# Kernel tuning notes

Hardware: AMD Instinct MI355X
Metric: run time of the kernel (lower is better)

The kernel has to match this reference:

```python
import math
import jax
import jax.numpy as jnp
from jax import lax
import numpy as np

D_MODEL = 2048
BATCH = 2
SEQ = 8192
DEPTH = 2

F32 = jnp.float32
HEAD_DIM = 64
GROUP_WIDTH = D_MODEL // 4
D_MIX = 4 * GROUP_WIDTH
CONV_WIDTH = 3
RWKV_HEADS = GROUP_WIDTH // HEAD_DIM
RWKV_DECAY_RANK = 96
RWKV_A_RANK = 96
RWKV_GATE_RANK = 128
RWKV_GN_EPS = 64e-5
ATT_HEADS = GROUP_WIDTH // HEAD_DIM
ATT_KV_HEADS = max(1, ATT_HEADS // 4)
WINDOW = 128
ATT_BLOCK = 128
N_BUCKETS = 32
NEG_INF = -1e30
S5_CH = 16
S5_GROUPS = GROUP_WIDTH // S5_CH
S5_STATE = 64
N_EXPERT_GROUPS = 4
EXPERTS_PER_GROUP = 8
N_EXPERTS = N_EXPERT_GROUPS * EXPERTS_PER_GROUP
TOP_K = 2
D_EXPERT = D_MODEL // 4
MOE_BLOCK = 128
ALPHA = (2 * DEPTH) ** 0.25
BETA = (8 * DEPTH) ** -0.25
LN_EPS = 1e-5
RW_OFF = 3 * GROUP_WIDTH
RW_COLS = 3 * GROUP_WIDTH + RWKV_DECAY_RANK + RWKV_A_RANK + RWKV_GATE_RANK
ATT_OFF = RW_OFF + RW_COLS
ATT_Q = ATT_HEADS * HEAD_DIM
ATT_KV = ATT_KV_HEADS * HEAD_DIM
S5_OFF = ATT_OFF + ATT_Q + 2 * ATT_KV
N_IN = S5_OFF + GROUP_WIDTH


def layer_norm(x, gain=None, bias=None, eps=LN_EPS):
    x32 = x.astype(F32)
    mean = jnp.mean(x32, axis=-1, keepdims=True)
    var = jnp.mean(jnp.square(x32 - mean), axis=-1, keepdims=True)
    y = (x32 - mean) * lax.rsqrt(var + eps)
    if gain is not None:
        y = y * gain.astype(F32) + bias.astype(F32)
    return y


def ada_input(x, shift, scale):
    return (layer_norm(x) * (1.0 + scale[:, None, :]) + shift[:, None, :]).astype(x.dtype)


def short_conv_mixer(b_gate, c_gate, h, conv_w):
    z = c_gate * h
    z = lax.conv_general_dilated(z, conv_w[:, None, :].astype(z.dtype), window_strides=(1,),
                                 padding=[(CONV_WIDTH - 1, 0)],
                                 dimension_numbers=('NWC', 'WIO', 'NWC'),
                                 feature_group_count=z.shape[-1])
    return b_gate * z


def wkv7_scan(r, decay, k, v, a_vec, b_vec):
    Bsz, _, H, N = r.shape

    def step(state, inp):
        r_t, w_t, k_t, v_t, a_t, b_t = inp
        sa = jnp.einsum('bhvk,bhk->bhv', state, a_t)
        state = (state * w_t[:, :, None, :] + v_t[..., :, None] * k_t[..., None, :]
                 + sa[..., :, None] * b_t[..., None, :])
        return state, jnp.einsum('bhvk,bhk->bhv', state, r_t)

    xs = tuple(jnp.swapaxes(t, 0, 1) for t in (r, decay, k, v, a_vec, b_vec))
    _, ys = lax.scan(step, jnp.zeros((Bsz, H, N, N), F32), xs)
    return jnp.swapaxes(ys, 0, 1)


def rwkv7_mixer(cols, mu, w0, w2, a0, a2, g2, k_k, k_a, r_k, gn_g, gn_b):
    Bsz, S, _ = cols.shape
    G = GROUP_WIDTH
    p = cols.astype(F32)
    p_prev = jnp.pad(p, ((0, 0), (1, 0), (0, 0)))[:, :-1]
    p = p + (p_prev - p) * mu.astype(F32)
    r, k, v = p[..., :G], p[..., G:2 * G], p[..., 2 * G:3 * G]
    o = 3 * G
    w_lo = p[..., o:o + RWKV_DECAY_RANK]
    o += RWKV_DECAY_RANK
    a_lo = p[..., o:o + RWKV_A_RANK]
    o += RWKV_A_RANK
    g_lo = p[..., o:o + RWKV_GATE_RANK]
    w = -jax.nn.softplus(-(w0 + jnp.tanh(w_lo) @ w2)) - 0.5
    decay = jnp.exp(-jnp.exp(w))
    a = jax.nn.sigmoid(a0 + a_lo @ a2)
    g = jax.nn.sigmoid(g_lo) @ g2

    def heads(t):
        return t.reshape(Bsz, S, RWKV_HEADS, HEAD_DIM)

    kk = heads(k * k_k)
    kk = kk / jnp.maximum(jnp.sqrt(jnp.sum(kk * kk, axis=-1, keepdims=True)), 1e-12)
    k = k * (1.0 + (a - 1.0) * k_a)
    rh, kh, vh = heads(r), heads(k), heads(v)
    y = wkv7_scan(rh, heads(decay), kh, vh, -kk, kk * heads(a))
    mean = jnp.mean(y, axis=-1, keepdims=True)
    var = jnp.mean(jnp.square(y - mean), axis=-1, keepdims=True)
    y = ((y - mean) * lax.rsqrt(var + RWKV_GN_EPS)).reshape(Bsz, S, G) * gn_g + gn_b
    bonus = jnp.sum(rh * kh * r_k, axis=-1, keepdims=True) * vh
    return (y + bonus.reshape(Bsz, S, G)) * g


def t5_bucket(rel):
    n = jnp.maximum(rel, 0)
    max_exact = N_BUCKETS // 2
    n_f = jnp.maximum(n, 1).astype(F32)
    large = max_exact + (jnp.log(n_f / max_exact) / math.log(WINDOW / max_exact)
                         * (N_BUCKETS - max_exact)).astype(jnp.int32)
    return jnp.where(n < max_exact, n, jnp.minimum(large, N_BUCKETS - 1))


def swa_sink_attention(q, k, v, sinks, rel_bias):
    Bsz, S, _ = q.shape
    nb = S // ATT_BLOCK
    rep = ATT_HEADS // ATT_KV_HEADS
    qb = q.astype(F32).reshape(Bsz, nb, ATT_BLOCK, ATT_KV_HEADS, rep, HEAD_DIM)

    def with_prev(t):
        t = t.astype(F32).reshape(Bsz, nb, ATT_BLOCK, ATT_KV_HEADS, HEAD_DIM)
        prev = jnp.concatenate([jnp.zeros_like(t[:, :1]), t[:, :-1]], axis=1)
        return jnp.concatenate([prev, t], axis=2)

    kw, vw = with_prev(k), with_prev(v)
    scores = jnp.einsum('bnqgrd,bnkgd->bngrqk', qb, kw) * (HEAD_DIM ** -0.5)
    qi = jnp.arange(ATT_BLOCK)[:, None]
    kj = jnp.arange(2 * ATT_BLOCK)[None, :]
    rel = qi + ATT_BLOCK - kj
    bias = rel_bias.astype(F32)[t5_bucket(rel)]
    bias = jnp.transpose(bias, (2, 0, 1)).reshape(ATT_KV_HEADS, rep, ATT_BLOCK, 2 * ATT_BLOCK)
    key_pos = jnp.arange(nb)[:, None] * ATT_BLOCK + kj - ATT_BLOCK
    valid = ((rel >= 0) & (rel < WINDOW))[None] & (key_pos >= 0)[:, None, :]
    scores = jnp.where(valid[None, :, None, None], scores + bias, NEG_INF)
    sink = jnp.broadcast_to(sinks.astype(F32).reshape(1, 1, ATT_KV_HEADS, rep, 1, 1),
                            scores.shape[:-1] + (1,))
    probs = jax.nn.softmax(jnp.concatenate([scores, sink], axis=-1), axis=-1)[..., :-1]
    out = jnp.einsum('bngrqk,bnkgd->bnqgrd', probs, vw)
    return out.reshape(Bsz, S, ATT_Q)


def s5_mixer(u, lam_re, lam_im, log_dt, b_re, b_im, c_re, c_im, d_skip, glu_w, glu_b):
    Bsz, S, _ = u.shape
    u32 = u.astype(F32).reshape(Bsz, S, S5_GROUPS, S5_CH)
    lr, li = lam_re.astype(F32), lam_im.astype(F32)
    delta = jnp.exp(log_dt.astype(F32))[:, None]
    mag = jnp.exp(lr * delta)
    ab_re, ab_im = mag * jnp.cos(li * delta), mag * jnp.sin(li * delta)
    den = lr * lr + li * li
    z_re = ((ab_re - 1.0) * lr + ab_im * li) / den
    z_im = (ab_im * lr - (ab_re - 1.0) * li) / den
    br, bi = b_re.astype(F32), b_im.astype(F32)
    bb_re = z_re[..., None] * br - z_im[..., None] * bi
    bb_im = z_re[..., None] * bi + z_im[..., None] * br
    bu_re = jnp.einsum('gpc,bsgc->bsgp', bb_re, u32)
    bu_im = jnp.einsum('gpc,bsgc->bsgp', bb_im, u32)
    a_re = jnp.broadcast_to(ab_re, (1, S) + ab_re.shape)
    a_im = jnp.broadcast_to(ab_im, (1, S) + ab_im.shape)

    def combine(e1, e2):
        a1r, a1i, b1r, b1i = e1
        a2r, a2i, b2r, b2i = e2
        return (a2r * a1r - a2i * a1i, a2r * a1i + a2i * a1r,
                a2r * b1r - a2i * b1i + b2r, a2r * b1i + a2i * b1r + b2i)

    _, _, xr, xi = lax.associative_scan(combine, (a_re, a_im, bu_re, bu_im), axis=1)
    y = (jnp.einsum('gcp,bsgp->bsgc', c_re.astype(F32), xr)
         - jnp.einsum('gcp,bsgp->bsgc', c_im.astype(F32), xi)
         + d_skip.astype(F32) * u32)
    y = jax.nn.gelu(y.reshape(Bsz, S, GROUP_WIDTH))
    return y * jax.nn.sigmoid(y @ glu_w.astype(F32) + glu_b.astype(F32))


def hierarchical_moe(h, wg, bg, we, be, w1, w3, w2):
    Bsz, S, D = h.shape
    T = Bsz * S
    ht = h.reshape(T, D)
    h32 = ht.astype(F32)
    g_probs = jax.nn.softmax(h32 @ wg.astype(F32) + bg.astype(F32), axis=-1)
    g_val, g_idx = lax.top_k(g_probs, 1)
    e_logits = (h32 @ we.astype(F32) + be.astype(F32)).reshape(T, N_EXPERT_GROUPS, EXPERTS_PER_GROUP)
    e_logits = jnp.take_along_axis(e_logits, g_idx[:, :, None], axis=1)[:, 0]
    e_val, e_idx = lax.top_k(e_logits, TOP_K)
    weights = jax.nn.softmax(e_val, axis=-1) * g_val
    expert_id = g_idx * EXPERTS_PER_GROUP + e_idx
    n_assign = T * TOP_K
    n_rows = ((n_assign + N_EXPERTS * (MOE_BLOCK - 1) + MOE_BLOCK - 1) // MOE_BLOCK) * MOE_BLOCK
    n_blocks = n_rows // MOE_BLOCK
    flat_e = expert_id.reshape(n_assign)
    flat_tok = jnp.repeat(jnp.arange(T, dtype=jnp.int32), TOP_K)
    order = jnp.argsort(flat_e)
    se, stok, sw = flat_e[order], flat_tok[order], weights.reshape(n_assign)[order]
    counts = jnp.bincount(flat_e, length=N_EXPERTS)
    padded = ((counts + MOE_BLOCK - 1) // MOE_BLOCK) * MOE_BLOCK
    pad_end = jnp.cumsum(padded)
    pad_start = pad_end - padded
    raw_start = jnp.cumsum(counts) - counts
    dest = pad_start[se] + (jnp.arange(n_assign) - raw_start[se])
    row_tok = jnp.zeros((n_rows,), jnp.int32).at[dest].set(stok)
    block_expert = jnp.minimum(
        jnp.searchsorted(pad_end, jnp.arange(n_blocks) * MOE_BLOCK, side='right'), N_EXPERTS - 1)
    xb = ht[row_tok].reshape(n_blocks, MOE_BLOCK, D)

    def expert_block(args):
        xblk, e = args
        return (jax.nn.silu(xblk @ w1[e]) * (xblk @ w3[e])) @ w2[e]

    yr = lax.map(expert_block, (xb, block_expert)).reshape(n_rows, D)
    ya = yr[dest].astype(F32) * sw[:, None]
    return jax.ops.segment_sum(ya, stok, num_segments=T).reshape(Bsz, S, D)


def setup_inputs(seed: int = 0) -> dict:
    key = jax.random.key(seed)
    keys = jax.random.split(key, 48)
    counter = [0]

    def nxt():
        k = keys[counter[0]]
        counter[0] += 1
        return k

    def nrm(shape, scale):
        return jax.random.normal(nxt(), shape, F32) * scale

    def unif(shape, lo, hi):
        return jax.random.uniform(nxt(), shape, F32, lo, hi)

    L, D, G = DEPTH, D_MODEL, GROUP_WIDTH
    col_scale = np.ones((N_IN,), np.float32)
# ... rest of the reference not shown
```

## Files before the change

kernel.hip:

```cpp
#include <hip/hip_runtime.h>
#include <cstdio>
#include <cstdint>
namespace pg8 {
#define PG8_LAS __attribute__((address_space(3)))
typedef unsigned short bf16_t;
typedef short bf16x8 __attribute__((ext_vector_type(8)));
typedef float f32x4 __attribute__((ext_vector_type(4)));
typedef unsigned u32x4 __attribute__((ext_vector_type(4)));
constexpr int BM = 256, BK = 64, HALF = 128, HTB = HALF * BK * 2  , STAGE_BYTES = 8 * HTB, NXCD = 8, WGM = 8;

__host__ __device__ __forceinline__ int lds_byte(int r, int c) { const int st = (r >> 4) * 2 + (c >> 5), rr = r & 15, cc = c & 31, ob = rr * 64 + cc * 2; return st * 1024 + (ob ^ (((ob >> 9) & 1) << 5)); }
__host__ __device__ __forceinline__ void stage_rc(int b, int& R, int& C) { const int st = b / 1024, sb = b % 1024, swz = sb ^ (((sb >> 9) & 1) << 5); R = (st >> 1) * 16 + swz / 64; C = (st & 1) * 32 + (swz % 64) / 2; }
__host__ __device__ __forceinline__ int perm32(int rho) { const int n = rho >> 4, i = rho & 15; return 8 * (i >> 2) + 4 * n + (i & 3); }


struct Unit { int pm, pn, po; };
struct Gemm { const bf16_t* A; const bf16_t* Bt; int K; };

struct StaticOrder {
    int nM, nN, nwg, G, c;
    __device__ void init(int M, int N, int G_, int c_) { nM = M / BM; nN = N / BM; nwg = nM * nN; G = G_; c = c_; }
    __device__ bool next(int i, Unit& u) const {
        const long L = (long)i * G + c; if (L >= nwg) return false;
        int wgid = (int)L; { const int q = nwg / NXCD, r = nwg % NXCD, xcd = wgid % NXCD, off = wgid / NXCD; wgid = (xcd < r ? xcd * (q + 1) : r * (q + 1) + (xcd - r) * q) + off; }
        const int nig = WGM * nN, gid = wgid / nig, fm = gid * WGM, gsz = (nM - fm) < WGM ? (nM - fm) : WGM;
        u.pm = fm + ((wgid % nig) % gsz); u.pn = (wgid % nig) / gsz; u.po = u.pn; return true;
    }
    __device__ __forceinline__ void a_ready(const Unit&) const {}
    __device__ __forceinline__ void done(const Unit&) const {}
};
struct GroupedOrder {
    int ntiles, npn, G, c; const int* tile_e;
    __device__ bool next(int i, Unit& u) const {
        const int L = i * G + c; if (L >= ntiles * npn) return false;
        const int t = L / npn, pn = L % npn; u.pm = t; u.po = pn; u.pn = tile_e[t] * npn + pn; return true;
    }
    __device__ __forceinline__ void a_ready(const Unit&) const {}
    __device__ __forceinline__ void done(const Unit&) const {}
};
__device__ __forceinline__ unsigned cvt_pk_bf16(float lo, float hi) { unsigned r; asm volatile("v_cvt_pk_bf16_f32 %0, %1, %2" : "=v"(r) : "v"(lo), "v"(hi)); return r; }
template <class Epi, class Sched, bool ALIGN_EPI = false, bool SP2 = false>
__device__ __forceinline__ void gemm_phase(PG8_LAS unsigned char* lds, const Gemm g, const Sched& S, const Epi& E) {
    int tid_ = threadIdx.x; asm volatile("" : "+v"(tid_));
    const int tid = tid_, wid = __builtin_amdgcn_readfirstlane(tid >> 6), lane = tid & 63, wr = wid >> 2, wc = wid & 3, fr = lane & 15, fq = lane >> 4;
    const int K = g.K, nt = K / BK;
    unsigned voffA[2], voffB[2];
#pragma unroll
    for (int i = 0; i < 2; ++i) { int R, C; stage_rc(tid * 16 + i * 8192, R, C); const int Rb = Epi::PERM ? ((R & ~31) + perm32(R & 31)) : R;
        voffA[i] = (unsigned)(R * K + C) * 2u; voffB[i] = (unsigned)(Rb * K + C) * 2u; }
    const size_t kstep = (size_t)(BK * 2);
    const size_t hstep = (size_t)HALF * K * 2;
    const size_t tstep = 2 * hstep;
    const unsigned ldsw = (unsigned)wid * 1024u;
    const int aoff = lds_byte(wr * 64 + fr, fq * 8), boff = lds_byte(wc * 32 + fr, fq * 8);
#define PG8_SA(b, h) (((b) * 2 + (h)) * HTB)
// ... 166 lines not shown
#define GAS __attribute__((address_space(1)))
#define LAS __attribute__((address_space(3)))
#define DI __device__ __forceinline__
typedef unsigned short bf16;
typedef unsigned v4u __attribute__((ext_vector_type(4)));
typedef unsigned v2u __attribute__((ext_vector_type(2)));
typedef float f32x4 __attribute__((ext_vector_type(4)));
typedef float f32x2 __attribute__((ext_vector_type(2)));
typedef int i32x2 __attribute__((ext_vector_type(2)));
typedef short bf16x8 __attribute__((ext_vector_type(8)));
typedef GAS unsigned gu32;
#define RLX_AGENT __ATOMIC_RELAXED, __HIP_MEMORY_SCOPE_AGENT
#define LDS_WAIT() asm volatile("s_waitcnt lgkmcnt(0)" ::: "memory")
#define VM_WAIT() asm volatile("s_waitcnt vmcnt(0)" ::: "memory")
using pg8::cvt_pk_bf16;
DI float bf_lo(unsigned u) { return __builtin_bit_cast(float, u << 16); }
DI float bf_hi(unsigned u) { return __builtin_bit_cast(float, u & 0xffff0000u); }
DI float bf1(bf16 b) { return __builtin_bit_cast(float, (unsigned)b << 16); }
DI float sigmoidf_(float x) { return 1.f / (1.f + __expf(-x)); }
DI float siluf_(float x) { return x / (1.f + __expf(-x)); }
DI float tanhf_(float x) { const float e = __expf(-2.f * fabsf(x)); const float t = (1.f - e) / (1.f + e); return x < 0.f ? -t : t; }
DI float gelu_tanh(float x) { const float u = 0.7978845608028654f * (x + 0.044715f * x * x * x); return 0.5f * x * (1.f + tanhf_(u)); }
template <int CTRL> DI float dppf(float x) { return __builtin_bit_cast(float, __builtin_amdgcn_update_dpp(0, __builtin_bit_cast(int, x), CTRL, 0xF, 0xF, true)); }
DI float allsum16(float x) { x += dppf<0xB1>(x); x += dppf<0x4E>(x); x += dppf<0x141>(x); x += dppf<0x140>(x); return x; }
DI float rdlane(float x, int l) { return __builtin_bit_cast(float, __builtin_amdgcn_readlane(__builtin_bit_cast(int, x), l)); }
DI float wave_sum(float v) { v = allsum16(v); return (rdlane(v, 0) + rdlane(v, 16)) + (rdlane(v, 32) + rdlane(v, 48)); }
DI bf16x8 as_frag(v4u v) { return __builtin_bit_cast(bf16x8, v); }
#define MFMA16(a, b, c) __builtin_amdgcn_mfma_f32_16x16x32_bf16((a), (b), (c), 0, 0, 0)

#define XB_TMO      128
#define XB_XCNT(j)  (256  + 64 * (j))
#define XB_XSUB(j)  (1280 + 64 * (j))
#define XB_XGEN(j)  (2304 + 64 * (j))
#define XB_TOP      3328
#define XB_TOPGEN   3392
#define XCD_BAR_WORDS 3456
// ... 405 lines not shown
        for (int s = 0; s < 3; ++s) { float v[8]; const int c = 1536 + 32 * s + 8 * fq; lerp8(pc + c, pp + c, hp, mu + c, v);
            v4u o; o.x = cvt_pk_bf16(tanhf_(v[0]), tanhf_(v[1])); o.y = cvt_pk_bf16(tanhf_(v[2]), tanhf_(v[3])); o.z = cvt_pk_bf16(tanhf_(v[4]), tanhf_(v[5])); o.w = cvt_pk_bf16(tanhf_(v[6]), tanhf_(v[7])); fw[s] = as_frag(o); }
#pragma unroll
        for (int s = 0; s < 3; ++s) { float v[8]; const int c = 1632 + 32 * s + 8 * fq; lerp8(pc + c, pp + c, hp, mu + c, v);
            v4u o; o.x = cvt_pk_bf16(v[0], v[1]); o.y = cvt_pk_bf16(v[2], v[3]); o.z = cvt_pk_bf16(v[4], v[5]); o.w = cvt_pk_bf16(v[6], v[7]); fa[s] = as_frag(o); }
#pragma unroll
        for (int s = 0; s < 4; ++s) { float v[8]; const int c = 1728 + 32 * s + 8 * fq; lerp8(pc + c, pp + c, hp, mu + c, v);
            v4u o; o.x = cvt_pk_bf16(sigmoidf_(v[0]), sigmoidf_(v[1])); o.y = cvt_pk_bf16(sigmoidf_(v[2]), sigmoidf_(v[3])); o.z = cvt_pk_bf16(sigmoidf_(v[4]), sigmoidf_(v[5])); o.w = cvt_pk_bf16(sigmoidf_(v[6]), sigmoidf_(v[7])); fg[s] = as_frag(o); }
        float ss = 0.f;
#pragma unroll
        for (int nt = 0; nt < 4; ++nt) { const int c = 64 * h + 16 * nt + 4 * fq; float k4[4]; lerp4(pc + 512 + c, pp + 512 + c, hp, mu + 512 + c, k4);
            const f32x4 kkw = *(const GAS f32x4*)(A->in[I_KK] + l * GW + c);
#pragma unroll
            for (int i = 0; i < 4; ++i) { const float kq = k4[i] * kkw[i]; ss += kq * kq; } }
        ss += __shfl_xor(ss, 16); ss += __shfl_xor(ss, 32);
        const float inv = 1.f / fmaxf(sqrtf(ss), 1e-12f);
        float br = 0.f, kr = 0.f, rkr = 0.f;
#pragma unroll 1
        for (int nt = 0; nt < 4; ++nt) { const int cb = 64 * h + 16 * nt, nrow = cb + fr;
            f32x4 aw = {0.f, 0.f, 0.f, 0.f}, ac = aw, ag = aw;
#pragma unroll
            for (int s = 0; s < 3; ++s) { aw = MFMA16(as_frag(*(const GAS v4u*)(L0 + nrow * 96 + 32 * s + 8 * fq)), fw[s], aw); ac = MFMA16(as_frag(*(const GAS v4u*)(L1 + nrow * 96 + 32 * s + 8 * fq)), fa[s], ac); }
#pragma unroll
            for (int s = 0; s < 4; ++s) ag = MFMA16(as_frag(*(const GAS v4u*)(L2 + nrow * 128 + 32 * s + 8 * fq)), fg[s], ag);
            const int c = cb + 4 * fq;
            float r4[4], k4[4], v4[4]; lerp4(pc + c, pp + c, hp, mu + c, r4); lerp4(pc + 512 + c, pp + 512 + c, hp, mu + 512 + c, k4); lerp4(pc + 1024 + c, pp + 1024 + c, hp, mu + 1024 + c, v4);
            const f32x4 w0 = *(const GAS f32x4*)(A->in[I_W0] + l * GW + c), a0 = *(const GAS f32x4*)(A->in[I_A0] + l * GW + c), kkw = *(const GAS f32x4*)(A->in[I_KK] + l * GW + c), kaw = *(const GAS f32x4*)(A->in[I_KA] + l * GW + c),
                        rkw = *(const GAS f32x4*)(A->in[I_RK] + l * GW + c);
            f32x4 o_wr, o_kp, o_de, o_v, o_g, o_al, o_be;
#pragma unroll
            for (int i = 0; i < 4; ++i) {
                const float x = -(w0[i] + aw[i]);
                const float sp = (x > 20.f) ? x : log1pf(__expf(x));
                const float wv = -sp - 0.5f, de = __expf(-__expf(wv));
                const float a = sigmoidf_(a0[i] + ac[i]);
                const float kn = k4[i] * kkw[i] * inv, be = kn * a;
                const float kpv = k4[i] * (1.f + (a - 1.f) * kaw[i]);
                o_al[i] = -kn; o_be[i] = be; o_de[i] = de; o_wr[i] = de * r4[i]; o_kp[i] = kpv; o_v[i] = v4[i]; o_g[i] = ag[i];
                br += be * r4[i]; kr += kpv * r4[i]; rkr += r4[i] * kpv * rkw[i]; }
            const size_t o = (size_t)t * GW + c;
            *(GAS f32x4*)(RW + 1 * RWB + o) = o_de;
#define RW_ST16(k_, v_) *(GAS v2u*)((bf16*)(RW + (k_) * RWB) + o) = (v2u){cvt_pk_bf16((v_)[0], (v_)[1]), cvt_pk_bf16((v_)[2], (v_)[3])}
            RW_ST16(0, o_al); RW_ST16(2, o_wr); RW_ST16(3, o_kp); RW_ST16(4, o_be); RW_ST16(5, o_v); RW_ST16(6, o_g); }
#undef RW_ST16
        br += __shfl_xor(br, 16); br += __shfl_xor(br, 32); kr += __shfl_xor(kr, 16); kr += __shfl_xor(kr, 32); rkr += __shfl_xor(rkr, 16); rkr += __shfl_xor(rkr, 32);
        if (fq == 0) SC[(size_t)t * 8 + h] = (f32x4){br, kr, rkr, 0.f};
    }
}

template <bool FINAL>
DI void s5_pass(KArgs A, const Frame& F, int l, int blk0, int nblk) {
    const bf16* P = (const bf16*)(A->ws + WS_P); const unsigned char* sc = A->ws + ws_s5c(l);
    f32x2* E = (f32x2*)(A->ws + WS_S5E); const f32x2* X0 = (const f32x2*)(A->ws + WS_S5X); bf16* YS = (bf16*)(A->ws + WS_YS);
    const int lane = F.lane, fr = lane & 15, fq = lane >> 4;
    const int gw = (F.blk - blk0) * NWAVES + F.wave, NGW = nblk * NWAVES;
    constexpr int XP = 272;
    LAS unsigned char* xs = F.lds + RING_OFF + F.wave * (32 * XP);
// ... 35 lines not shown
                    const float y0 = gelu_tanh(acc[0] + dk.x * bf_lo(uq.x)), y1 = gelu_tanh(acc[1] + dk.y * bf_hi(uq.x)), y2 = gelu_tanh(acc[2] + dk.z * bf_lo(uq.y)), y3 = gelu_tanh(acc[3] + dk.w * bf_hi(uq.y));
                    v2u o; o.x = cvt_pk_bf16(y0, y1); o.y = cvt_pk_bf16(y2, y3); *(GAS v2u*)(YS + (size_t)t * GW + c) = o; }
                LDS_WAIT();
            }
        }
        if (!FINAL) E[(size_t)item * 64 + lane] = (f32x2){xr, xi};
    }
}
DI void s5_carry(KArgs A, const Frame& F, int l, int blk0) {
    const int i = (F.blk - blk0) * NT + F.tid; if (i < 0 || i >= BATCH * 32 * 64) return;
    const int bg = i >> 6, p = i & 63, g = bg & 31;
    const f32x4 lam = ((const f32x4*)(A->ws + ws_s5c(l) + S5C_LAM))[g * 64 + p];
    const f32x2* E = (const f32x2*)(A->ws + WS_S5E) + (size_t)bg * 128 * 64 + p; f32x2* X0 = (f32x2*)(A->ws + WS_S5X) + (size_t)bg * 128 * 64 + p;
    float xr = 0.f, xi = 0.f;
#pragma unroll 1
    for (int c0 = 0; c0 < 128; c0 += 8) { f32x2 e[8];
#pragma unroll
        for (int k = 0; k < 8; ++k) e[k] = E[(size_t)(c0 + k) * 64];
#pragma unroll
        for (int k = 0; k < 8; ++k) { X0[(size_t)(c0 + k) * 64] = (f32x2){xr, xi}; const float nr = lam.z * xr - lam.w * xi + e[k].x, ni = lam.z * xi + lam.w * xr + e[k].y; xr = nr; xi = ni; } }
}

constexpr int SCH = 32;
constexpr int SB_VEC = 5 * SCH * 64 * 4, SB_V = SCH * 16 * 4, SB_SC = SCH * 8, SB_BYTES = SB_VEC + SB_V + SB_SC;
DI void rwkv_scan(KArgs A, const Frame& F, int blk_) {
    const int bh = blk_ >> 2, q = blk_ & 3, b = bh >> 3, h = bh & 7;
    const float* RW = (const float*)(A->ws + WS_RW); const f32x4* SC = (const f32x4*)(A->ws + WS_RWSC); float* Yo = (float*)(A->ws + WS_RW) + 7 * RWB;
    const int lane = F.lane, w = F.wave;
    const bool loader = (w >= 4); const int lt = F.tid - 256;
    const int rho = lane >> 4, kq = lane & 15;
    f32x2 sa = {0.f, 0.f}, sb = {0.f, 0.f};
    constexpr int NCH = SEQ / SCH;
#define SCAN_LOAD(c_) do { const size_t tb_ = (size_t)b * SEQ + (size_t)(c_) * SCH; \
        _Pragma("unroll") for (int i = 0; i < 4; ++i) { const int idx = lt + 256 * i, ai = idx >> 8, arr = ai + (ai > 0), rem = idx & 255, row = rem >> 3, c8 = rem & 7; \
            rvh[i] = *(const GAS v4u*)((const bf16*)(RW + (size_t)arr * RWB) + (tb_ + row) * GW + 64 * h + 8 * c8); } \
// ... 33 lines not shown
            for (int t = 0; t < SCH; t += 2) {
                SCAN_LD(B_, t + 1); __builtin_amdgcn_sched_barrier(0);
                SCAN_STEP(A_, t); __builtin_amdgcn_sched_barrier(0);
                if (t + 2 < SCH) SCAN_LD(A_, t + 2);
                __builtin_amdgcn_sched_barrier(0);
                SCAN_STEP(B_, t + 1); __builtin_amdgcn_sched_barrier(0);
                if ((t & 15) == 14) yp[(size_t)(t - 14) * GW] = ysel;
            }
        }
        __syncthreads();
    }
#undef SCAN_LD
#undef SCAN_STEP
}
#define CKEN 7
#define CK_SEL_MASK 0
#define CK_SEL_VAL 0
#ifndef CHUNK_Y_TO_Z
#define CHUNK_Y_TO_Z 0
#endif
constexpr int CK_BT = 0, CK_KT = 8192, CK_RT = 16384, CK_VT = 24576  , CK_WT = 32768  , CK_U0T = 40960  , CK_S0 = 49152  ,
              CK_MTH = 57344, CK_MTL = 65536  , CK_GT = 73728  ,
              CK_BTT = 90112  , CK_KTT = 98304  , CK_WTT = 106496  , CK_PC = 114688  , CK_STRIDE = 114944;
typedef __bf16 bf2_t __attribute__((ext_vector_type(2)));
DI unsigned cvt_pk_safe(float lo, float hi) { const bf2_t r = __builtin_convertvector((f32x2){lo, hi}, bf2_t); return __builtin_bit_cast(unsigned, r); }
DI unsigned short bfbits(float x) { return (unsigned short)(cvt_pk_safe(x, 0.f) & 0xffffu); }
DI v4u ld16(const unsigned char* p) { return *(const GAS v4u*)p; }
DI v2u ld8(const unsigned char* p) { return *(const GAS v2u*)p; }
DI float ldfc(const float* p) { return *p; }
#define CK_SYNC() do { asm volatile("s_waitcnt vmcnt(0)" ::: "memory"); __builtin_amdgcn_fence(__ATOMIC_ACQUIRE, "agent"); asm volatile("s_waitcnt vmcnt(0)" ::: "memory"); } while (0)

DI void rwkv_chunk_stage1(KArgs A, const Frame& F, int item, LAS float* xs) {
    const int b = item >> 10, h = (item >> 7) & 7, c = item & 127, lane = F.lane, fr = lane & 15, fq = lane >> 4;
    const size_t t0 = (size_t)b * SEQ + 64 * c;
    const float* RW = (const float*)(A->ws + WS_RW);
    unsigned char* ck = A->ws + WS_CK + (size_t)item * CK_STRIDE;
    float* atf = (float*)(A->ws + WS_RW) + (size_t)(item >> 10) * 2 * RWB + RWB / 2 + (size_t)(item & 1023) * 4096;
    const float* dec = RW + 1 * RWB + t0 * GW + 64 * h + lane;
    const bf16* pal = (const bf16*)(RW + 0 * RWB) + t0 * GW + 64 * h + lane; const bf16* pwr = (const bf16*)(RW + 2 * RWB) + t0 * GW + 64 * h + lane;
    const bf16* pkp = (const bf16*)(RW + 3 * RWB) + t0 * GW + 64 * h + lane; const bf16* pbe = (const bf16*)(RW + 4 * RWB) + t0 * GW + 64 * h + lane;
// ... 116 lines not shown
        S2_GLD(P_##g[0], sg, 0); S2_GLD(P_##g[1], sg, 1024); S2_GLD(P_##g[2], sg, 2048); S2_GLD(P_##g[3], sg, 3072); \
        S2_GLD(P_##m[0][0], sm0, 0); S2_GLD(P_##m[0][1], sm0, 1024); S2_GLD(P_##m[1][0], sm0, 2048); S2_GLD(P_##m[1][1], sm0, 3072); \
        S2_GLD(P_##m[2][0], sm1, 0); S2_GLD(P_##m[2][1], sm1, 1024); S2_GLD(P_##m[3][0], sm1, 2048); S2_GLD(P_##m[3][1], sm1, 3072); } while (0)
#define S2_WAIT(P_, N_) do { asm volatile("s_waitcnt vmcnt(" #N_ ")" : "+v"(P_##g[0]), "+v"(P_##g[1]), "+v"(P_##g[2]), "+v"(P_##g[3]), "+v"(P_##m[0][0]), "+v"(P_##m[0][1]), "+v"(P_##m[1][0]), "+v"(P_##m[1][1]), \
        "+v"(P_##m[2][0]), "+v"(P_##m[2][1]), "+v"(P_##m[3][0]), "+v"(P_##m[3][1]) :: "memory"); } while (0)
#define S2_STEP(P_, c_) do { unsigned char* ck_ = ck0 + (size_t)(c_) * CK_STRIDE; v4u sh[2]; \
        _Pragma("unroll") for (int s = 0; s < 2; ++s) { \
            const unsigned a0 = cvt_pk_safe(acc[2 * s][0], acc[2 * s][1]), a1 = cvt_pk_safe(acc[2 * s][2], acc[2 * s][3]), b0 = cvt_pk_safe(acc[2 * s + 1][0], acc[2 * s + 1][1]), b1 = cvt_pk_safe(acc[2 * s + 1][2], acc[2 * s + 1][3]); \
            sh[s] = (v4u){a0, a1, b0, b1}; \
            *(GAS v2u*)(ck_ + CK_S0 + (16 * vt + fr) * 128 + (32 * s + 4 * fq) * 2) = (v2u){a0, a1}; \
            *(GAS v2u*)(ck_ + CK_S0 + (16 * vt + fr) * 128 + (32 * s + 16 + 4 * fq) * 2) = (v2u){b0, b1}; } \
        _Pragma("unroll") for (int t2 = 0; t2 < 4; ++t2) { f32x4 d = P_##g[t2]; \
            d = MFMA16(as_frag(P_##m[t2][0]), as_frag(sh[0]), d); d = MFMA16(as_frag(P_##m[t2][1]), as_frag(sh[1]), d); acc[t2] = d; } } while (0)
    f32x4 Ag[4], Bg[4], Cg[4]; v4u Am[4][2], Bm[4][2], Cm[4][2];
    S2_LOAD(A, 0); S2_LOAD(B, 1); S2_LOAD(C, 2);
#pragma unroll 1
    for (int c = 0; c < 126; c += 3) {
        S2_WAIT(A, 24); S2_STEP(A, c); S2_LOAD(A, c + 3);
        S2_WAIT(B, 28); S2_STEP(B, c + 1); if (c + 4 < 128) S2_LOAD(B, c + 4);
        S2_WAIT(C, 32); S2_STEP(C, c + 2); if (c + 5 < 128) S2_LOAD(C, c + 5);
    }
    S2_WAIT(A, 0); S2_STEP(A, 126); S2_WAIT(B, 0); S2_STEP(B, 127);
#undef S2_GLD
#undef S2_LOAD
#undef S2_WAIT
#undef S2_STEP
}
DI void rwkv_chunk_stage3(KArgs A, const Frame& F, int item) {
    const int b = item >> 10, h = (item >> 7) & 7, c = item & 127, lane = F.lane, fr = lane & 15, fq = lane >> 4;
    const size_t t0 = (size_t)b * SEQ + 64 * c;
    const unsigned char* ck = A->ws + WS_CK + (size_t)item * CK_STRIDE;
    float* Yo = (CHUNK_Y_TO_Z ? (float*)(A->ws + WS_Z) : (float*)(A->ws + WS_RW) + 7 * RWB) + t0 * GW + 64 * h;
    bf16x8 s0f[4][2], uf[4][2];
#pragma unroll
// ... 185 lines not shown

constexpr int NPH = 15;
#ifdef ONLY_PHASE
#define IN(k) ((((k) % NPH) == ONLY_PHASE) && lo <= (k) && (k) < hi)
#else
#define IN(k) (lo <= (k) && (k) < hi)
#endif
#ifndef REPMASK
#define REPMASK 0
#endif
#ifndef BARREP
#define BARREP 1
#endif
#define REP4A 1
#define REP4B 1
#define NREP(k) (1 + ((REPMASK >> (k)) & 1))
#define SEAM(k) do { if (IN(k) && IN((k) + 1)) { for (int br_ = 0; br_ < BARREP; ++br_) xcd_barrier(bar); } } while (0)
template <int l> DI void run_layer(KArgs A0, LAS unsigned char* lds, const XcdBarrier& bar, const int lo, const int hi) {
    KArgs A = A0; Frame F;
    {
        constexpr int p0 = l * NPH;

        for (int rep_ = 0; rep_ < NREP(0); ++rep_) { A = launder(A0); F = mkframe(lds); if (IN(p0 + 0) && l == 0) phase_wprep_a(A, F, l, F.blk * NWAVES + F.wave, F.G * NWAVES);
        } SEAM(p0 + 0);
        for (int rep_ = 0; rep_ < NREP(1); ++rep_) { A = launder(A0); F = mkframe(lds); if (IN(p0 + 1) && l == 0) phase_ln_in(A, F, l);
        } SEAM(p0 + 1);
        for (int rep_ = 0; rep_ < NREP(2); ++rep_) { A = launder(A0); F = mkframe(lds); if (IN(p0 + 2)) { pg8::Gemm g{(const bf16*)(A->ws + WS_H), (const bf16*)(A->ws + ws_win(l)), D}; pg8::StaticOrder S; S.init(T, NINP, F.G, F.blk);
            EpiP E{(bf16*)(A->ws + WS_P), NINP}; pg8::gemm_phase<EpiP, pg8::StaticOrder, true, true>(F.lds + RING_OFF, g, S, E); }
        } SEAM(p0 + 2);
        for (int rep_ = 0; rep_ < NREP(3); ++rep_) { A = launder(A0); F = mkframe(lds); if (IN(p0 + 3)) { rwkv_prep_part(A, F, l, 0, F.G); s5_pass<false>(A, F, l, 0, F.G); }
        } SEAM(p0 + 3);
        for (int rep_ = 0; rep_ < NREP(4); ++rep_) { A = launder(A0); F = mkframe(lds); if (IN(p0 + 4)) {
            if (F.blk < 8) s5_carry(A, F, l, 0);
            attn_part(A, F, l, 0, F.G, 0, 256);
            __syncthreads();
            { const int item = F.blk * NWAVES + F.wave; if (CKEN & 1) if (item < 2048) rwkv_chunk_stage1(A, F, item, (LAS float*)(F.lds + RING_OFF + F.wave * 16384)); } }
        } SEAM(p0 + 4);
        for (int rep_ = 0; rep_ < NREP(5); ++rep_) { A = launder(A0); F = mkframe(lds); if (IN(p0 + 5)) {
            if (F.blk < 8) { const int i = F.blk * NWAVES + F.wave; if (CKEN & 2) rwkv_chunk_stage2(A, F, i >> 2, i & 3); }
            else if (CHUNK_Y_TO_Z && F.blk < 72) rwkv_scan(A, F, F.blk - 8);
            else { constexpr int B0 = CHUNK_Y_TO_Z ? 72 : 8; s5_pass<true>(A, F, l, B0, F.G - B0); conv_part(A, F, l, B0, F.G - B0); __syncthreads();
                for (int r4_ = 0; r4_ < REP4B; ++r4_) phase_wprep_b(A, F, l, B0 * NWAVES, (F.G - B0) * NWAVES);
                if (l + 1 < DEPTH) phase_wprep_a(A, F, l + 1, (F.blk - B0) * NWAVES + F.wave, (F.G - B0) * NWAVES); } }
        } SEAM(p0 + 5);
        for (int rep_ = 0; rep_ < NREP(6); ++rep_) { A = launder(A0); F = mkframe(lds); if (IN(p0 + 6)) {
            if (F.blk < 128) { pg8::Gemm g{(const bf16*)(A->ws + WS_YS), (const bf16*)(A->ws + WS_GLU), 512}; pg8::StaticOrder S; S.init(T, 512, 128, F.blk);
                EpiGlu E{(const bf16*)(A->ws + WS_YS), (bf16*)(A->ws + WS_YCAT), A->in[I_GLUB] + l * GW}; pg8::gemm_phase<EpiGlu, pg8::StaticOrder, true, true>(F.lds + RING_OFF, g, S, E); }
            else { for (int item = (F.blk - 128) * NWAVES + F.wave; item < 2048; item += (F.G - 128) * NWAVES) if (CKEN & 4) rwkv_chunk_stage3(A, F, item); } }
        } SEAM(p0 + 6);
        for (int rep_ = 0; rep_ < NREP(7); ++rep_) { A = launder(A0); F = mkframe(lds); if (IN(p0 + 7)) rwkv_post_part(A, F, l, 0, F.G);
        } SEAM(p0 + 7);
        for (int rep_ = 0; rep_ < NREP(8); ++rep_) { A = launder(A0); F = mkframe(lds); if (IN(p0 + 8)) { LAS float* g1p = (LAS float*)(F.lds + XTRA_OFF); stage_mod(A, g1p, l, 2, 1.f, F.tid); __syncthreads();
            pg8::Gemm g{(const bf16*)(A->ws + WS_YCAT), (const bf16*)(A->ws + WS_WOUT), D}; pg8::StaticOrder S; S.init(T, D, F.G, F.blk);
            const float* xin = (l == 0) ? A->in[I_X] : (const float*)A->out; EpiZ E{xin, (float*)(A->ws + WS_Z), g1p}; pg8::gemm_phase<EpiZ, pg8::StaticOrder, true, true>(F.lds + RING_OFF, g, S, E); }
        } SEAM(p0 + 8);
        for (int rep_ = 0; rep_ < NREP(9); ++rep_) { A = launder(A0); F = mkframe(lds); if (IN(p0 + 9)) phase_ln2(A, F, l);
        } SEAM(p0 + 9);
        for (int rep_ = 0; rep_ < NREP(10); ++rep_) { A = launder(A0); F = mkframe(lds); if (IN(p0 + 10)) phase_router(A, F, l);
        } SEAM(p0 + 10);
        for (int rep_ = 0; rep_ < NREP(11); ++rep_) { A = launder(A0); F = mkframe(lds); if (IN(p0 + 11)) phase_dispatch(A, F);
        } SEAM(p0 + 11);
        for (int rep_ = 0; rep_ < NREP(12); ++rep_) { A = launder(A0); F = mkframe(lds); if (IN(p0 + 12)) { const int* te = (const int*)(A->ws + WS_MISC + MI_TILEE); pg8::Gemm g{(const bf16*)(A->ws + WS_XB), (const bf16*)(A->ws + WS_W13), D};
            pg8::GroupedOrder S{te[MAXTILES], 4, F.G, F.blk, te}; EpiMoeA E{(bf16*)(A->ws + WS_HMID)}; pg8::gemm_phase<EpiMoeA, pg8::GroupedOrder, true, true>(F.lds + RING_OFF, g, S, E); }
        } SEAM(p0 + 12);
        for (int rep_ = 0; rep_ < NREP(13); ++rep_) { A = launder(A0); F = mkframe(lds); if (IN(p0 + 13)) { const int* te = (const int*)(A->ws + WS_MISC + MI_TILEE); pg8::Gemm g{(const bf16*)(A->ws + WS_HMID), (const bf16*)(A->ws + WS_W2), DEXP};
            pg8::GroupedOrder S{te[MAXTILES], 8, F.G, F.blk, te}; EpiMoeB E{(bf16*)(A->ws + WS_YR), (const float*)(A->ws + WS_MISC + MI_ROWW)}; pg8::gemm_phase<EpiMoeB, pg8::GroupedOrder, true, true>(F.lds + RING_OFF, g, S, E); }
        } SEAM(p0 + 13);
        for (int rep_ = 0; rep_ < NREP(14); ++rep_) { A = launder(A0); F = mkframe(lds); if (IN(p0 + 14)) phase_ln3(A, F, l, A->out);
        } SEAM(p0 + 14);
    }
}
__global__ void __launch_bounds__(NT, 2) hybrid_fwd(Args Aval) {
    KArgs A0 = (KArgs)__builtin_amdgcn_kernarg_segment_ptr(); KArgs A = A0;
    extern __shared__ __attribute__((aligned(16))) unsigned char lds[];
    Frame F;
    F.lds = (LAS unsigned char*)lds;
    F.tid = threadIdx.x; F.lane = F.tid & 63; F.wave = __builtin_amdgcn_readfirstlane(F.tid >> 6);
    F.G = gridDim.x; F.blk = blockIdx.x;
    volatile LAS unsigned* MISC = (volatile LAS unsigned*)(F.lds + MISC_OFF);
    for (int u = F.tid; u < 1024 / 4; u += NT) ((LAS unsigned*)(F.lds + LDSCTL_OFF))[u] = 0u;
    __syncthreads();
    XcdBarrier bar = xcd_barrier_post((unsigned*)(A->ws + WS_CTL) + CW_BAR, MISC + 8);
    const int lo = A->ph_lo, hi = A->ph_hi;
    run_layer<0>(A0, (LAS unsigned char*)lds, bar, lo, hi);
// ... 36 lines not shown
```

Before: 3.946 ms.

## Spread RWKV stage2 over more workgroups, use fast reciprocals, deepen S5 carry unroll

RWKV chunk stage2 now runs on 16 workgroups with four waves each, where it previously ran on 8 workgroups using all waves. Its software pipeline gets a peeled prologue and looser wait counts. The sigmoid, silu, tanh and normalisation divides, plus log1p, are replaced by hardware reciprocal and fast log approximations. The S5 carry loop prefetches 32 elements instead of 8, and the RWKV prep stores switch to a compiler bf16 conversion. The change also adds repetition macros, barriers for profiling reps and an s_nop before the inline cvt. It trades some accuracy and extra instructions for less serial latency.

Result: faster. 3.722 ms (-5.7%).

```diff
diff --git a/kernel.hip b/kernel.hip
--- a/kernel.hip
+++ b/kernel.hip
@@ -38,7 +38,7 @@
     __device__ __forceinline__ void a_ready(const Unit&) const {}
     __device__ __forceinline__ void done(const Unit&) const {}
 };
-__device__ __forceinline__ unsigned cvt_pk_bf16(float lo, float hi) { unsigned r; asm volatile("v_cvt_pk_bf16_f32 %0, %1, %2" : "=v"(r) : "v"(lo), "v"(hi)); return r; }
+__device__ __forceinline__ unsigned cvt_pk_bf16(float lo, float hi) { unsigned r; asm volatile("s_nop 0\n\tv_cvt_pk_bf16_f32 %0, %1, %2" : "=v"(r) : "v"(lo), "v"(hi)); return r; }
 template <class Epi, class Sched, bool ALIGN_EPI = false, bool SP2 = false>
 __device__ __forceinline__ void gemm_phase(PG8_LAS unsigned char* lds, const Gemm g, const Sched& S, const Epi& E) {
     int tid_ = threadIdx.x; asm volatile("" : "+v"(tid_));
@@ -235,12 +235,15 @@
 #define LDS_WAIT() asm volatile("s_waitcnt lgkmcnt(0)" ::: "memory")
 #define VM_WAIT() asm volatile("s_waitcnt vmcnt(0)" ::: "memory")
 using pg8::cvt_pk_bf16;
+typedef __bf16 bf2_t __attribute__((ext_vector_type(2)));
+DI unsigned cvt_pk_safe(float lo, float hi) { const bf2_t r = __builtin_convertvector((f32x2){lo, hi}, bf2_t); return __builtin_bit_cast(unsigned, r); }
 DI float bf_lo(unsigned u) { return __builtin_bit_cast(float, u << 16); }
 DI float bf_hi(unsigned u) { return __builtin_bit_cast(float, u & 0xffff0000u); }
 DI float bf1(bf16 b) { return __builtin_bit_cast(float, (unsigned)b << 16); }
-DI float sigmoidf_(float x) { return 1.f / (1.f + __expf(-x)); }
-DI float siluf_(float x) { return x / (1.f + __expf(-x)); }
-DI float tanhf_(float x) { const float e = __expf(-2.f * fabsf(x)); const float t = (1.f - e) / (1.f + e); return x < 0.f ? -t : t; }
+DI float rcpf_(float x) { return __builtin_amdgcn_rcpf(x); }
+DI float sigmoidf_(float x) { return rcpf_(1.f + __expf(-x)); }
+DI float siluf_(float x) { return x * rcpf_(1.f + __expf(-x)); }
+DI float tanhf_(float x) { const float e = __expf(-2.f * fabsf(x)); const float t = (1.f - e) * rcpf_(1.f + e); return x < 0.f ? -t : t; }
 DI float gelu_tanh(float x) { const float u = 0.7978845608028654f * (x + 0.044715f * x * x * x); return 0.5f * x * (1.f + tanhf_(u)); }
 template <int CTRL> DI float dppf(float x) { return __builtin_bit_cast(float, __builtin_amdgcn_update_dpp(0, __builtin_bit_cast(int, x), CTRL, 0xF, 0xF, true)); }
 DI float allsum16(float x) { x += dppf<0xB1>(x); x += dppf<0x4E>(x); x += dppf<0x141>(x); x += dppf<0x140>(x); return x; }
@@ -676,7 +679,7 @@
 #pragma unroll
             for (int i = 0; i < 4; ++i) { const float kq = k4[i] * kkw[i]; ss += kq * kq; } }
         ss += __shfl_xor(ss, 16); ss += __shfl_xor(ss, 32);
-        const float inv = 1.f / fmaxf(sqrtf(ss), 1e-12f);
+        const float inv = rcpf_(fmaxf(sqrtf(ss), 1e-12f));
         float br = 0.f, kr = 0.f, rkr = 0.f;
 #pragma unroll 1
         for (int nt = 0; nt < 4; ++nt) { const int cb = 64 * h + 16 * nt, nrow = cb + fr;
@@ -693,7 +696,7 @@
 #pragma unroll
             for (int i = 0; i < 4; ++i) {
                 const float x = -(w0[i] + aw[i]);
-                const float sp = (x > 20.f) ? x : log1pf(__expf(x));
+                const float sp = (x > 20.f) ? x : __logf(1.f + __expf(x));
                 const float wv = -sp - 0.5f, de = __expf(-__expf(wv));
                 const float a = sigmoidf_(a0[i] + ac[i]);
                 const float kn = k4[i] * kkw[i] * inv, be = kn * a;
@@ -702,7 +705,7 @@
                 br += be * r4[i]; kr += kpv * r4[i]; rkr += r4[i] * kpv * rkw[i]; }
             const size_t o = (size_t)t * GW + c;
             *(GAS f32x4*)(RW + 1 * RWB + o) = o_de;
-#define RW_ST16(k_, v_) *(GAS v2u*)((bf16*)(RW + (k_) * RWB) + o) = (v2u){cvt_pk_bf16((v_)[0], (v_)[1]), cvt_pk_bf16((v_)[2], (v_)[3])}
+#define RW_ST16(k_, v_) *(GAS v2u*)((bf16*)(RW + (k_) * RWB) + o) = (v2u){cvt_pk_safe((v_)[0], (v_)[1]), cvt_pk_safe((v_)[2], (v_)[3])}
             RW_ST16(0, o_al); RW_ST16(2, o_wr); RW_ST16(3, o_kp); RW_ST16(4, o_be); RW_ST16(5, o_v); RW_ST16(6, o_g); }
 #undef RW_ST16
         br += __shfl_xor(br, 16); br += __shfl_xor(br, 32); kr += __shfl_xor(kr, 16); kr += __shfl_xor(kr, 32); rkr += __shfl_xor(rkr, 16); rkr += __shfl_xor(rkr, 32);
@@ -768,11 +771,11 @@
     const f32x2* E = (const f32x2*)(A->ws + WS_S5E) + (size_t)bg * 128 * 64 + p; f32x2* X0 = (f32x2*)(A->ws + WS_S5X) + (size_t)bg * 128 * 64 + p;
     float xr = 0.f, xi = 0.f;
 #pragma unroll 1
-    for (int c0 = 0; c0 < 128; c0 += 8) { f32x2 e[8];
-#pragma unroll
-        for (int k = 0; k < 8; ++k) e[k] = E[(size_t)(c0 + k) * 64];
-#pragma unroll
-        for (int k = 0; k < 8; ++k) { X0[(size_t)(c0 + k) * 64] = (f32x2){xr, xi}; const float nr = lam.z * xr - lam.w * xi + e[k].x, ni = lam.z * xi + lam.w * xr + e[k].y; xr = nr; xi = ni; } }
+    for (int c0 = 0; c0 < 128; c0 += 32) { f32x2 e[32];
+#pragma unroll
+        for (int k = 0; k < 32; ++k) e[k] = E[(size_t)(c0 + k) * 64];
+#pragma unroll
+        for (int k = 0; k < 32; ++k) { X0[(size_t)(c0 + k) * 64] = (f32x2){xr, xi}; const float nr = lam.z * xr - lam.w * xi + e[k].x, ni = lam.z * xi + lam.w * xr + e[k].y; xr = nr; xi = ni; } }
 }
 
 constexpr int SCH = 32;
@@ -836,6 +839,7 @@
 #undef SCAN_STEP
 }
 #define CKEN 7
+constexpr int S2WG = 16;
 #define CK_SEL_MASK 0
 #define CK_SEL_VAL 0
 #ifndef CHUNK_Y_TO_Z
@@ -844,8 +848,6 @@
 constexpr int CK_BT = 0, CK_KT = 8192, CK_RT = 16384, CK_VT = 24576  , CK_WT = 32768  , CK_U0T = 40960  , CK_S0 = 49152  ,
               CK_MTH = 57344, CK_MTL = 65536  , CK_GT = 73728  ,
               CK_BTT = 90112  , CK_KTT = 98304  , CK_WTT = 106496  , CK_PC = 114688  , CK_STRIDE = 114944;
-typedef __bf16 bf2_t __attribute__((ext_vector_type(2)));
-DI unsigned cvt_pk_safe(float lo, float hi) { const bf2_t r = __builtin_convertvector((f32x2){lo, hi}, bf2_t); return __builtin_bit_cast(unsigned, r); }
 DI unsigned short bfbits(float x) { return (unsigned short)(cvt_pk_safe(x, 0.f) & 0xffffu); }
 DI v4u ld16(const unsigned char* p) { return *(const GAS v4u*)p; }
 DI v2u ld8(const unsigned char* p) { return *(const GAS v2u*)p; }
@@ -992,10 +994,13 @@
             d = MFMA16(as_frag(P_##m[t2][0]), as_frag(sh[0]), d); d = MFMA16(as_frag(P_##m[t2][1]), as_frag(sh[1]), d); acc[t2] = d; } } while (0)
     f32x4 Ag[4], Bg[4], Cg[4]; v4u Am[4][2], Bm[4][2], Cm[4][2];
     S2_LOAD(A, 0); S2_LOAD(B, 1); S2_LOAD(C, 2);
+    S2_WAIT(A, 24); S2_STEP(A, 0); S2_LOAD(A, 3);
+    S2_WAIT(B, 28); S2_STEP(B, 1); S2_LOAD(B, 4);
+    S2_WAIT(C, 32); S2_STEP(C, 2); S2_LOAD(C, 5);
 #pragma unroll 1
-    for (int c = 0; c < 126; c += 3) {
-        S2_WAIT(A, 24); S2_STEP(A, c); S2_LOAD(A, c + 3);
-        S2_WAIT(B, 28); S2_STEP(B, c + 1); if (c + 4 < 128) S2_LOAD(B, c + 4);
+    for (int c = 3; c < 126; c += 3) {
+        S2_WAIT(A, 32); S2_STEP(A, c); S2_LOAD(A, c + 3);
+        S2_WAIT(B, 32); S2_STEP(B, c + 1); if (c + 4 < 128) S2_LOAD(B, c + 4);
         S2_WAIT(C, 32); S2_STEP(C, c + 2); if (c + 5 < 128) S2_LOAD(C, c + 5);
     }
     S2_WAIT(A, 0); S2_STEP(A, 126); S2_WAIT(B, 0); S2_STEP(B, 127);
@@ -1211,6 +1216,13 @@
 #endif
 #define REP4A 1
 #define REP4B 1
+#define REP_S2 1
+#define REP_PREP 1
+#define REP_S5A 1
+#define REP_S5C 1
+#define REP_CONV 1
+#define REP_ATT 1
+#define REP_ST1 1
 #define NREP(k) (1 + ((REPMASK >> (k)) & 1))
 #define SEAM(k) do { if (IN(k) && IN((k) + 1)) { for (int br_ = 0; br_ < BARREP; ++br_) xcd_barrier(bar); } } while (0)
 template <int l> DI void run_layer(KArgs A0, LAS unsigned char* lds, const XcdBarrier& bar, const int lo, const int hi) {
@@ -1219,52 +1231,52 @@
         constexpr int p0 = l * NPH;
 
         for (int rep_ = 0; rep_ < NREP(0); ++rep_) { A = launder(A0); F = mkframe(lds); if (IN(p0 + 0) && l == 0) phase_wprep_a(A, F, l, F.blk * NWAVES + F.wave, F.G * NWAVES);
-        } SEAM(p0 + 0);
+        if (NREP(0) > 1) __syncthreads(); } SEAM(p0 + 0);
         for (int rep_ = 0; rep_ < NREP(1); ++rep_) { A = launder(A0); F = mkframe(lds); if (IN(p0 + 1) && l == 0) phase_ln_in(A, F, l);
-        } SEAM(p0 + 1);
+        if (NREP(1) > 1) __syncthreads(); } SEAM(p0 + 1);
         for (int rep_ = 0; rep_ < NREP(2); ++rep_) { A = launder(A0); F = mkframe(lds); if (IN(p0 + 2)) { pg8::Gemm g{(const bf16*)(A->ws + WS_H), (const bf16*)(A->ws + ws_win(l)), D}; pg8::StaticOrder S; S.init(T, NINP, F.G, F.blk);
             EpiP E{(bf16*)(A->ws + WS_P), NINP}; pg8::gemm_phase<EpiP, pg8::StaticOrder, true, true>(F.lds + RING_OFF, g, S, E); }
-        } SEAM(p0 + 2);
-        for (int rep_ = 0; rep_ < NREP(3); ++rep_) { A = launder(A0); F = mkframe(lds); if (IN(p0 + 3)) { rwkv_prep_part(A, F, l, 0, F.G); s5_pass<false>(A, F, l, 0, F.G); }
-        } SEAM(p0 + 3);
+        if (NREP(2) > 1) __syncthreads(); } SEAM(p0 + 2);
+        for (int rep_ = 0; rep_ < NREP(3); ++rep_) { A = launder(A0); F = mkframe(lds); if (IN(p0 + 3)) { for (int q_ = 0; q_ < REP_PREP; ++q_) rwkv_prep_part(A, F, l, 0, F.G); for (int q_ = 0; q_ < REP_S5A; ++q_) s5_pass<false>(A, F, l, 0, F.G); }
+        if (NREP(3) > 1) __syncthreads(); } SEAM(p0 + 3);
         for (int rep_ = 0; rep_ < NREP(4); ++rep_) { A = launder(A0); F = mkframe(lds); if (IN(p0 + 4)) {
             if (F.blk < 8) s5_carry(A, F, l, 0);
-            attn_part(A, F, l, 0, F.G, 0, 256);
+            for (int q_ = 0; q_ < REP_ATT; ++q_) attn_part(A, F, l, 0, F.G, 0, 256);
             __syncthreads();
-            { const int item = F.blk * NWAVES + F.wave; if (CKEN & 1) if (item < 2048) rwkv_chunk_stage1(A, F, item, (LAS float*)(F.lds + RING_OFF + F.wave * 16384)); } }
-        } SEAM(p0 + 4);
+            { const int item = F.blk * NWAVES + F.wave; for (int q_ = 0; q_ < REP_ST1; ++q_) if (CKEN & 1) if (item < 2048) rwkv_chunk_stage1(A, F, item, (LAS float*)(F.lds + RING_OFF + F.wave * 16384)); } }
+        if (NREP(4) > 1) __syncthreads(); } SEAM(p0 + 4);
         for (int rep_ = 0; rep_ < NREP(5); ++rep_) { A = launder(A0); F = mkframe(lds); if (IN(p0 + 5)) {
-            if (F.blk < 8) { const int i = F.blk * NWAVES + F.wave; if (CKEN & 2) rwkv_chunk_stage2(A, F, i >> 2, i & 3); }
+            if (F.blk < S2WG) { for (int r2_ = 0; r2_ < REP_S2; ++r2_) if (F.wave < 4) rwkv_chunk_stage2(A, F, F.blk, F.wave); }
             else if (CHUNK_Y_TO_Z && F.blk < 72) rwkv_scan(A, F, F.blk - 8);
-            else { constexpr int B0 = CHUNK_Y_TO_Z ? 72 : 8; s5_pass<true>(A, F, l, B0, F.G - B0); conv_part(A, F, l, B0, F.G - B0); __syncthreads();
+            else { constexpr int B0 = CHUNK_Y_TO_Z ? 72 : S2WG; for (int q_ = 0; q_ < REP_S5C; ++q_) s5_pass<true>(A, F, l, B0, F.G - B0); for (int q_ = 0; q_ < REP_CONV; ++q_) conv_part(A, F, l, B0, F.G - B0); __syncthreads();
                 for (int r4_ = 0; r4_ < REP4B; ++r4_) phase_wprep_b(A, F, l, B0 * NWAVES, (F.G - B0) * NWAVES);
                 if (l + 1 < DEPTH) phase_wprep_a(A, F, l + 1, (F.blk - B0) * NWAVES + F.wave, (F.G - B0) * NWAVES); } }
-        } SEAM(p0 + 5);
+        if (NREP(5) > 1) __syncthreads(); } SEAM(p0 + 5);
         for (int rep_ = 0; rep_ < NREP(6); ++rep_) { A = launder(A0); F = mkframe(lds); if (IN(p0 + 6)) {
             if (F.blk < 128) { pg8::Gemm g{(const bf16*)(A->ws + WS_YS), (const bf16*)(A->ws + WS_GLU), 512}; pg8::StaticOrder S; S.init(T, 512, 128, F.blk);
                 EpiGlu E{(const bf16*)(A->ws + WS_YS), (bf16*)(A->ws + WS_YCAT), A->in[I_GLUB] + l * GW}; pg8::gemm_phase<EpiGlu, pg8::StaticOrder, true, true>(F.lds + RING_OFF, g, S, E); }
             else { for (int item = (F.blk - 128) * NWAVES + F.wave; item < 2048; item += (F.G - 128) * NWAVES) if (CKEN & 4) rwkv_chunk_stage3(A, F, item); } }
-        } SEAM(p0 + 6);
+        if (NREP(6) > 1) __syncthreads(); } SEAM(p0 + 6);
         for (int rep_ = 0; rep_ < NREP(7); ++rep_) { A = launder(A0); F = mkframe(lds); if (IN(p0 + 7)) rwkv_post_part(A, F, l, 0, F.G);
-        } SEAM(p0 + 7);
+        if (NREP(7) > 1) __syncthreads(); } SEAM(p0 + 7);
         for (int rep_ = 0; rep_ < NREP(8); ++rep_) { A = launder(A0); F = mkframe(lds); if (IN(p0 + 8)) { LAS float* g1p = (LAS float*)(F.lds + XTRA_OFF); stage_mod(A, g1p, l, 2, 1.f, F.tid); __syncthreads();
             pg8::Gemm g{(const bf16*)(A->ws + WS_YCAT), (const bf16*)(A->ws + WS_WOUT), D}; pg8::StaticOrder S; S.init(T, D, F.G, F.blk);
             const float* xin = (l == 0) ? A->in[I_X] : (const float*)A->out; EpiZ E{xin, (float*)(A->ws + WS_Z), g1p}; pg8::gemm_phase<EpiZ, pg8::StaticOrder, true, true>(F.lds + RING_OFF, g, S, E); }
-        } SEAM(p0 + 8);
+        if (NREP(8) > 1) __syncthreads(); } SEAM(p0 + 8);
         for (int rep_ = 0; rep_ < NREP(9); ++rep_) { A = launder(A0); F = mkframe(lds); if (IN(p0 + 9)) phase_ln2(A, F, l);
-        } SEAM(p0 + 9);
+        if (NREP(9) > 1) __syncthreads(); } SEAM(p0 + 9);
         for (int rep_ = 0; rep_ < NREP(10); ++rep_) { A = launder(A0); F = mkframe(lds); if (IN(p0 + 10)) phase_router(A, F, l);
-        } SEAM(p0 + 10);
+        if (NREP(10) > 1) __syncthreads(); } SEAM(p0 + 10);
         for (int rep_ = 0; rep_ < NREP(11); ++rep_) { A = launder(A0); F = mkframe(lds); if (IN(p0 + 11)) phase_dispatch(A, F);
-        } SEAM(p0 + 11);
+        if (NREP(11) > 1) __syncthreads(); } SEAM(p0 + 11);
         for (int rep_ = 0; rep_ < NREP(12); ++rep_) { A = launder(A0); F = mkframe(lds); if (IN(p0 + 12)) { const int* te = (const int*)(A->ws + WS_MISC + MI_TILEE); pg8::Gemm g{(const bf16*)(A->ws + WS_XB), (const bf16*)(A->ws + WS_W13), D};
             pg8::GroupedOrder S{te[MAXTILES], 4, F.G, F.blk, te}; EpiMoeA E{(bf16*)(A->ws + WS_HMID)}; pg8::gemm_phase<EpiMoeA, pg8::GroupedOrder, true, true>(F.lds + RING_OFF, g, S, E); }
-        } SEAM(p0 + 12);
+        if (NREP(12) > 1) __syncthreads(); } SEAM(p0 + 12);
         for (int rep_ = 0; rep_ < NREP(13); ++rep_) { A = launder(A0); F = mkframe(lds); if (IN(p0 + 13)) { const int* te = (const int*)(A->ws + WS_MISC + MI_TILEE); pg8::Gemm g{(const bf16*)(A->ws + WS_HMID), (const bf16*)(A->ws + WS_W2), DEXP};
             pg8::GroupedOrder S{te[MAXTILES], 8, F.G, F.blk, te}; EpiMoeB E{(bf16*)(A->ws + WS_YR), (const float*)(A->ws + WS_MISC + MI_ROWW)}; pg8::gemm_phase<EpiMoeB, pg8::GroupedOrder, true, true>(F.lds + RING_OFF, g, S, E); }
-        } SEAM(p0 + 13);
+        if (NREP(13) > 1) __syncthreads(); } SEAM(p0 + 13);
         for (int rep_ = 0; rep_ < NREP(14); ++rep_) { A = launder(A0); F = mkframe(lds); if (IN(p0 + 14)) phase_ln3(A, F, l, A->out);
-        } SEAM(p0 + 14);
+        if (NREP(14) > 1) __syncthreads(); } SEAM(p0 + 14);
     }
 }
 __global__ void __launch_bounds__(NT, 2) hybrid_fwd(Args Aval) {
```
